# Kernel tuning notes

Hardware: AMD Instinct MI355X
Metric: run time of the kernel (lower is better)

Reference implementation:

```python
import math
import jax
import jax.numpy as jnp
from jax import lax
import numpy as np

D_MODEL = 1024
BATCH = 8
SEQ = 8192
DEPTH = 4

CTX_LEN = 256
GRID_W = 64
ROPE_BASE = 10000.0
NORM_EPS = 1e-6

MLA_HEADS = 6
MLA_NOPE = 64
MLA_ROPE = 32
MLA_QK = MLA_NOPE + MLA_ROPE
MLA_V = 64
MLA_Q_RANK = 384
MLA_KV_RANK = 256
DENSE_BLOCK = 128

S5_GROUPS = 16
S5_GROUP_CH = 16
S5_CH = S5_GROUPS * S5_GROUP_CH
S5_STATE = 64

SWA_HEADS = 6
SWA_KV_HEADS = 2
SWA_HEAD_DIM = 64
SWA_WINDOW = 128
SWA_BLOCK = 128

MIX_W = MLA_HEADS * MLA_V + S5_CH + SWA_HEADS * SWA_HEAD_DIM
IN_SPLITS = (MLA_Q_RANK, MLA_KV_RANK, MLA_ROPE, S5_CH,
             SWA_HEADS * SWA_HEAD_DIM, SWA_KV_HEADS * SWA_HEAD_DIM, SWA_KV_HEADS * SWA_HEAD_DIM)
IN_W = sum(IN_SPLITS)
IN_OFFSETS = tuple(int(o) for o in np.cumsum(IN_SPLITS)[:-1])

D_FF = 2816


F32 = jnp.float32


def rms_norm(x, g):
    xf = x.astype(F32)
    y = xf * lax.rsqrt(jnp.mean(xf * xf, axis=-1, keepdims=True) + NORM_EPS)
    return (y * g.astype(F32)).astype(x.dtype)


def axial_rope_tables(rows, cols, rot_dim):
    n_freq = rot_dim // 4
    inv = ROPE_BASE ** (-jnp.arange(n_freq, dtype=F32) / n_freq)
    ang = jnp.concatenate([rows.astype(F32)[:, None] * inv[None, :],
                           cols.astype(F32)[:, None] * inv[None, :]], axis=-1)
    return jnp.cos(ang), jnp.sin(ang)


def apply_rope(x, tables):
    cos, sin = tables
    cos = cos[None, :, None, :].astype(x.dtype)
    sin = sin[None, :, None, :].astype(x.dtype)
    x1, x2 = jnp.split(x, 2, axis=-1)
    return jnp.concatenate([x1 * cos - x2 * sin, x1 * sin + x2 * cos], axis=-1)


def mla_queries(c_q, g_lora, w_uq, g_qk, rope):
    b, t, _ = c_q.shape
    q = (rms_norm(c_q, g_lora) @ w_uq).reshape(b, t, MLA_HEADS, MLA_QK)
    q = rms_norm(q, g_qk)
    if rope is not None:
        q = jnp.concatenate([q[..., :MLA_NOPE], apply_rope(q[..., MLA_NOPE:], rope)], axis=-1)
    return q


def mla_keys_values(c_kv, k_rope, g_lora, w_ukv, g_qk, rope):
    b, t, _ = c_kv.shape
    kv = (rms_norm(c_kv, g_lora) @ w_ukv).reshape(b, t, MLA_HEADS, MLA_NOPE + MLA_V)
    k_nope, v = kv[..., :MLA_NOPE], kv[..., MLA_NOPE:]
    k_r = jnp.broadcast_to(k_rope[:, :, None, :], (b, t, MLA_HEADS, MLA_ROPE))
    k = rms_norm(jnp.concatenate([k_nope, k_r], axis=-1), g_qk)
    if rope is not None:
        k = jnp.concatenate([k[..., :MLA_NOPE], apply_rope(k[..., MLA_NOPE:], rope)], axis=-1)
    return k, v


def mla_latent_attention(q, k_lat, v_lat, k_ctx, v_ctx):
    b, t, h, _ = q.shape
    keys = jnp.concatenate([k_lat, k_ctx], axis=1)
    vals = jnp.concatenate([v_lat, v_ctx], axis=1)
    n_blk = t // DENSE_BLOCK
    q_blocks = jnp.moveaxis(q.reshape(b, n_blk, DENSE_BLOCK, h, MLA_QK), 1, 0)

    def one_block(qb):
        s = jnp.einsum('bqhd,bkhd->bhqk', qb, keys).astype(F32) * (MLA_QK ** -0.5)
        p = jax.nn.softmax(s, axis=-1).astype(vals.dtype)
        return jnp.einsum('bhqk,bkhd->bqhd', p, vals)

    out = lax.map(one_block, q_blocks)
    return jnp.moveaxis(out, 0, 1).reshape(b, t, h * MLA_V)


def mla_context_attention(q, k, v):
    b, t, h, _ = q.shape
    s = jnp.einsum('bqhd,bkhd->bhqk', q, k).astype(F32) * (MLA_QK ** -0.5)
    p = jax.nn.softmax(s, axis=-1).astype(v.dtype)
    return jnp.einsum('bhqk,bkhd->bqhd', p, v).reshape(b, t, h * MLA_V)


def s5_discretize(a_re, a_im, log_dt, b_re, b_im):
    lam = lax.complex(a_re.astype(F32), a_im.astype(F32))
    dt = jnp.exp(log_dt.astype(F32))[:, None]
    a_bar = jnp.exp(lam * dt)
    b_mat = lax.complex(b_re.astype(F32), b_im.astype(F32))
    b_bar = ((a_bar - 1.0) / lam)[:, :, None] * b_mat
    return a_bar, b_bar


def _linear_recurrence_combine(e1, e2):
    a1, b1 = e1
    a2, b2 = e2
    return a1 * a2, a2[:, None] * b1 + b2


def s5_scan(u, a_bar, b_bar, h0, reverse):
    bu = jnp.einsum('btgh,gph->tbgp', u.astype(jnp.complex64), b_bar)
    if h0 is not None:
        bu = bu.at[-1 if reverse else 0].add(a_bar * h0)
    a = jnp.broadcast_to(a_bar, (bu.shape[0],) + a_bar.shape)
    _, h = lax.associative_scan(_linear_recurrence_combine, (a, bu), reverse=reverse, axis=0)
    return h


def s5_readout(h, c_mat):
    return jnp.real(jnp.einsum('tbgp,ghp->btgh', h, c_mat))


def s5_bidirectional(u_lat, u_ctx, a_re, a_im, log_dt, b_re, b_im, c_re, c_im, d_skip, w_glu, b_glu,
                     need_ctx):
    b, t, _ = u_lat.shape
    n_ctx = u_ctx.shape[1]
    ul = u_lat.astype(F32)
    uc = u_ctx.astype(F32)
    ul_g = ul.reshape(b, t, S5_GROUPS, S5_GROUP_CH)
    uc_g = uc.reshape(b, n_ctx, S5_GROUPS, S5_GROUP_CH)
    d32 = d_skip.astype(F32)
    y_lat = d32 * ul
    y_ctx = d32 * uc if need_ctx else None
    for direction in range(2):
        reverse = direction == 1
        a_bar, b_bar = s5_discretize(a_re[direction], a_im[direction], log_dt[direction],
                                     b_re[direction], b_im[direction])
        c_mat = lax.complex(c_re[direction].astype(F32), c_im[direction].astype(F32))
        h_ctx = s5_scan(uc_g, a_bar, b_bar, None, reverse)
        h0 = h_ctx[0] if reverse else h_ctx[-1]
        h_lat = s5_scan(ul_g, a_bar, b_bar, h0, reverse)
        y_lat = y_lat + s5_readout(h_lat, c_mat).reshape(b, t, S5_CH)
        if need_ctx:
            y_ctx = y_ctx + s5_readout(h_ctx, c_mat).reshape(b, n_ctx, S5_CH)

    def half_glu(y):
        z = jax.nn.gelu(y)
        return z * jax.nn.sigmoid(z @ w_glu.astype(F32) + b_glu.astype(F32))

    out_lat = half_glu(y_lat).astype(u_lat.dtype)
    out_ctx = half_glu(y_ctx).astype(u_ctx.dtype) if need_ctx else None
    return out_lat, out_ctx


def swa_queries(q_raw, g_qk, rope):
    b, t, _ = q_raw.shape
    q = rms_norm(q_raw.reshape(b, t, SWA_HEADS, SWA_HEAD_DIM), g_qk)
    return apply_rope(q, rope) if rope is not None else q


def swa_keys_values(k_raw, v_raw, g_qk, rope):
    b, t, _ = k_raw.shape
    k = rms_norm(k_raw.reshape(b, t, SWA_KV_HEADS, SWA_HEAD_DIM), g_qk)
    if rope is not None:
        k = apply_rope(k, rope)
    return k, v_raw.reshape(b, t, SWA_KV_HEADS, SWA_HEAD_DIM)


def swa_latent_attention(q, k, v, k_ctx, v_ctx, sink):
    b, t, h, d = q.shape
    blk = SWA_BLOCK
    n_blk = t // blk
    rep = h // SWA_KV_HEADS
    n_ctx = k_ctx.shape[1]
    qb = q.reshape(b, n_blk, blk, SWA_KV_HEADS, rep, d)

    def band(z):
        zp = jnp.pad(z, ((0, 0), (blk, blk), (0, 0), (0, 0))).reshape(b, n_blk + 2, blk, SWA_KV_HEADS, d)
        return jnp.concatenate([zp[:, :-2], zp[:, 1:-1], zp[:, 2:]], axis=2)

    kb, vb = band(k), band(v)
    q_pos = jnp.arange(n_blk)[:, None] * blk + jnp.arange(blk)[None, :]
    k_pos = jnp.arange(n_blk)[:, None] * blk - blk + jnp.arange(3 * blk)[None, :]
    rel = k_pos[:, None, :] - q_pos[:, :, None]
    valid = (jnp.abs(rel) <= SWA_WINDOW) & (k_pos[:, None, :] >= 0) & (k_pos[:, None, :] < t)
    scale = d ** -0.5
    s_band = jnp.einsum('bnqgrd,bnkgd->bngrqk', qb, kb).astype(F32) * scale
    s_band = jnp.where(valid[None, :, None, None], s_band, -jnp.inf)
    s_ctx = jnp.einsum('bnqgrd,blgd->bngrql', qb, k_ctx).astype(F32) * scale
    s_sink = jnp.broadcast_to(sink.astype(F32).reshape(SWA_KV_HEADS, rep)[None, None, :, :, None, None],
                              s_ctx.shape[:-1] + (1,))
    p = jax.nn.softmax(jnp.concatenate([s_sink, s_ctx, s_band], axis=-1), axis=-1).astype(v.dtype)
    out = (jnp.einsum('bngrql,blgd->bnqgrd', p[..., 1:1 + n_ctx], v_ctx)
           + jnp.einsum('bngrqk,bnkgd->bnqgrd', p[..., 1 + n_ctx:], vb))
    return out.reshape(b, t, h * d)


def swa_context_attention(q, k, v, sink):
    b, t, h, d = q.shape
    rep = h // SWA_KV_HEADS
    qg = q.reshape(b, t, SWA_KV_HEADS, rep, d)
    s = jnp.einsum('bqgrd,bkgd->bgrqk', qg, k).astype(F32) * (d ** -0.5)
    s_sink = jnp.broadcast_to(sink.astype(F32).reshape(SWA_KV_HEADS, rep)[None, :, :, None, None],
                              s.shape[:-1] + (1,))
    p = jax.nn.softmax(jnp.concatenate([s_sink, s], axis=-1), axis=-1)[..., 1:].astype(v.dtype)
    return jnp.einsum('bgrqk,bkgd->bqgrd', p, v).reshape(b, t, h * d)


def conv_ffn(h, w_up, conv_w, conv_b, w_down):
    u = h @ w_up
    up = jnp.pad(u, ((0, 0), (1, 1), (0, 0)))
    u = up[:, :-2] * conv_w[0] + up[:, 1:-1] * conv_w[1] + up[:, 2:] * conv_w[2] + conv_b
    a, g = jnp.split(u, 2, axis=-1)
    return (jax.nn.silu(g) * a) @ w_down


def setup_inputs(seed: int = 0) -> dict:
    key = jax.random.key(seed)
    keys = iter(jax.random.split(key, 48))

    def nrm(shape, scale):
        return scale * jax.random.normal(next(keys), shape, F32)

    L, D = DEPTH, D_MODEL
    G, P, Hg = S5_GROUPS, S5_STATE, S5_GROUP_CH
    state_idx = jnp.arange(P, dtype=F32)
    return {
        'x': nrm((BATCH, SEQ, D), 1.0),
        'c': nrm((BATCH, D), 1.0),
        'ctx': nrm((BATCH, CTX_LEN, D), 1.0),
        'c_ctx': nrm((D,), 1.0),
        'w_mod': nrm((L, D, 6 * D), 0.5 * D ** -0.5),
        'b_mod': nrm((L, 6 * D), 0.01),
        'norm1': 1.0 + nrm((L, D), 0.1),
        'w_in': nrm((L, D, IN_W), D ** -0.5),
        'mla_q_lora_g': 1.0 + nrm((L, MLA_Q_RANK), 0.1),
        'mla_w_uq': nrm((L, MLA_Q_RANK, MLA_HEADS * MLA_QK), MLA_Q_RANK ** -0.5),
        'mla_kv_lora_g': 1.0 + nrm((L, MLA_KV_RANK), 0.1),
        'mla_w_ukv': nrm((L, MLA_KV_RANK, MLA_HEADS * (MLA_NOPE + MLA_V)), MLA_KV_RANK ** -0.5),
        'mla_q_norm': 1.0 + nrm((L, MLA_QK), 0.1),
        'mla_k_norm': 1.0 + nrm((L, MLA_QK), 0.1),
        's5_a_re': -0.5 + nrm((L, 2, G, P), 0.01),
        's5_a_im': math.pi * state_idx + nrm((L, 2, G, P), 0.01),
        's5_log_dt': jax.random.uniform(next(keys), (L, 2, G), F32, math.log(1e-3), math.log(1e-1)),
# ... rest of the reference not shown
```

## Files before the change

### kernel.hip

```cpp
#include <hip/hip_runtime.h>
#include <hip/hip_cooperative_groups.h>
#include <cstdio>
#include <cstdint>
namespace cg = cooperative_groups;

typedef unsigned short u16;
typedef short bf16x8 __attribute__((ext_vector_type(8)));
typedef short s16x4 __attribute__((ext_vector_type(4)));
typedef float f32x16 __attribute__((ext_vector_type(16)));
typedef float f32x4 __attribute__((ext_vector_type(4)));
typedef float f32x2 __attribute__((ext_vector_type(2)));
typedef unsigned u32x4 __attribute__((ext_vector_type(4)));
typedef unsigned u32x2 __attribute__((ext_vector_type(2)));
typedef __bf16 bf16x2_t __attribute__((ext_vector_type(2)));
#define DI __device__ __forceinline__
#define LAS __attribute__((address_space(3)))

constexpr int DM = 1024, NBATCH = 8, TLAT = 8192, NLAYER = 4, TCTX = 256;
constexpr int MLAT = NBATCH * TLAT, MCTX = NBATCH * TCTX, MTOT = MLAT + MCTX;
constexpr int PROJ_LD = 928, DFF = 2816;
constexpr float EPS = 1e-6f, LOG2E = 1.4426950408889634f;
constexpr int NTHREADS = 512;
constexpr int PITCH = 144;
constexpr int LDS_SCR = 2048;
constexpr int LDS_TOTAL = LDS_SCR + 256 * 528;

constexpr size_t al256(size_t x) { return (x + 255) / 256 * 256; }
constexpr size_t OFF_CTXX = 0;
constexpr size_t OFF_MOD = OFF_CTXX + (size_t)MCTX * DM * 4;
constexpr size_t OFF_ROPE = OFF_MOD + al256((size_t)NLAYER * 9 * 6144 * 4);
constexpr size_t ROPE_COSA = 0, ROPE_SINA = (size_t)TLAT * 16 * 4, ROPE_COSS = 2 * ROPE_SINA, ROPE_SINS = ROPE_COSS + (size_t)TLAT * 32 * 4;
constexpr size_t OFF_S5PW = OFF_ROPE + 2 * (size_t)TLAT * 16 * 4 + 2 * (size_t)TLAT * 32 * 4;
constexpr size_t OFF_S5Q = OFF_S5PW + (size_t)NLAYER * 2 * 16 * 64 * 65 * 16;
constexpr size_t OFF_W = OFF_S5Q + (size_t)NLAYER * 2 * 16 * 64 * 16;
constexpr size_t W_IN = 0, W_OUT = W_IN + (size_t)1664 * 1024, W_UP = W_OUT + (size_t)1024 * 1024, W_DN = W_UP + (size_t)5632 * 1024,
                 W_UQ = W_DN + (size_t)1024 * 2816, W_UKV = W_UQ + (size_t)576 * 384, W_GLU = W_UKV + (size_t)768 * 256, W_LAYER = W_GLU + (size_t)256 * 256;
constexpr size_t OFF_S5T = OFF_W + (size_t)NLAYER * W_LAYER * 2;
constexpr size_t S5_KC = 0, S5_BST = S5_KC + (size_t)16 * 127 * 256, S5_MRD = S5_BST + (size_t)16 * 256 * 1024, S5_LAYER = S5_MRD + (size_t)16 * 1024 * 256;
constexpr size_t OFF_H = OFF_S5T + (size_t)NLAYER * S5_LAYER * 2;
constexpr size_t OFF_MIX = OFF_H + (size_t)MTOT * 1024 * 2;
constexpr size_t OFF_SST = OFF_MIX + (size_t)MTOT * 1024 * 2;
constexpr size_t OFF_HIN = OFF_SST + (size_t)1056 * 16 * 256 * 4;
constexpr size_t OFF_ZB = OFF_HIN + (size_t)1056 * 16 * 256 * 2;
constexpr size_t OFF_BIG = OFF_ZB + (size_t)MTOT * 256 * 2;
constexpr size_t OFF_PROJ = OFF_BIG;
constexpr size_t OFF_QM = OFF_PROJ + (size_t)MTOT * PROJ_LD * 2;
constexpr size_t OFF_KM = OFF_QM + (size_t)MTOT * 576 * 2;
constexpr size_t OFF_VM = OFF_KM + (size_t)MTOT * 576 * 2;
constexpr size_t OFF_QS = OFF_VM + (size_t)MTOT * 384 * 2;
constexpr size_t OFF_KS = OFF_QS + (size_t)MTOT * 384 * 2;
constexpr size_t OFF_VS = OFF_KS + (size_t)MTOT * 128 * 2;
constexpr size_t OFF_END1 = OFF_VS + (size_t)MTOT * 128 * 2;
constexpr size_t OFF_ACT = OFF_BIG;
constexpr size_t OFF_END2 = OFF_ACT + (size_t)MTOT * DFF * 2;
constexpr size_t OFF_ZERO = OFF_END1 > OFF_END2 ? OFF_END1 : OFF_END2;
constexpr size_t WS_NEED = OFF_ZERO + 8192;

struct P {
  const float *x, *c, *ctx, *c_ctx, *w_mod, *b_mod, *norm1, *w_in, *q_lora_g, *w_uq, *kv_lora_g, *w_ukv, *q_norm, *k_norm, *a_re, *a_im, *log_dt, *b_re, *b_im, *c_re,
      *c_im, *s5_d, *w_glu, *b_glu, *sq_norm, *sk_norm, *sink, *w_out, *norm2, *w_up, *conv_w, *conv_b, *w_down;
  float* out;
  char* ws;
};

DI unsigned pk2(float a, float b) { f32x2 v = {a, b}; bf16x2_t r = __builtin_convertvector(v, bf16x2_t); return __builtin_bit_cast(unsigned, r); }
DI float bflo(unsigned w) { return __uint_as_float(w << 16); }
DI float bfhi(unsigned w) { return __uint_as_float(w & 0xffff0000u); }
DI int otid() { int t = threadIdx.x; asm volatile("" : "+v"(t)); return t; }
DI int crow(int r, int hi) { return (r & 3) + 8 * (r >> 2) + 4 * hi; }
DI f32x16 mfma(bf16x8 a, bf16x8 b, f32x16 c) { return __builtin_amdgcn_mfma_f32_32x32x16_bf16(a, b, c, 0, 0, 0); }
DI float ex2(float x) { return __builtin_amdgcn_exp2f(x); }
DI float rcpf_(float x) { return __builtin_amdgcn_rcpf(x); }
DI float xsum32(float v) { auto rr = __builtin_amdgcn_permlane32_swap(__float_as_uint(v), __float_as_uint(v), false, false); return __uint_as_float(rr[0]) + __uint_as_float(rr[1]); }
DI float xmax32(float v) { auto rr = __builtin_amdgcn_permlane32_swap(__float_as_uint(v), __float_as_uint(v), false, false); return fmaxf(__uint_as_float(rr[0]), __uint_as_float(rr[1])); }
DI void st4(u16* p, float a, float b, float c, float d) { u32x2 w = {pk2(a, b), pk2(c, d)}; *(u32x2*)p = w; }
DI float silu_f(float g) { return g * rcpf_(1.f + ex2(-g * LOG2E)); }
DI float sigmoid_f(float g) { return rcpf_(1.f + ex2(-g * LOG2E)); }
DI float gelu_tanh(float x) { const float u = 0.7978845608028654f * (x + 0.044715f * x * x * x); const float th = 1.f - 2.f * rcpf_(1.f + ex2(2.f * LOG2E * u)); return 0.5f * x * (1.f + th); }
DI float* xrow(const P& p, int m) { return m < MLAT ? p.out + (size_t)m * DM : (float*)(p.ws + OFF_CTXX) + (size_t)(m - MLAT) * DM; }
DI int modidx(int m) { return m < MLAT ? (m >> 13) : 8; }
DI const float* modv(const P& p, int l, int mi) { return (const float*)(p.ws + OFF_MOD) + ((size_t)l * 9 + mi) * 6144; }
DI size_t head_row(int m, int h, int H) {
  if (m < MLAT) return ((size_t)((m >> 13) * H + h) << 13) + (m & 8191);
  const int r = m - MLAT; return (size_t)NBATCH * H * TLAT + (size_t)((r >> 8) * H + h) * TCTX + (r & 255);
}
DI u16* wl(const P& p, int l) { return (u16*)(p.ws + OFF_W) + (size_t)l * W_LAYER; }
DI u16* s5t(const P& p, int l) { return (u16*)(p.ws + OFF_S5T) + (size_t)l * S5_LAYER; }
DI int s5_tokbase(int row) { return row < 1024 ? (row >> 7) * TLAT + (row & 127) * 64 : MLAT + ((row - 1024) >> 2) * TCTX + ((row - 1024) & 3) * 64; }

DI int tile_steps(int MT, int NT, int RM, int RN) {
  if (gridDim.x == 256) { const int SM = (MT + RM - 1) / RM, SN = (NT + RN - 1) / RN; return (SM * SN + 7) >> 3; }
  return (MT * NT + gridDim.x - 1) / gridDim.x;
}
DI bool tile_get(int s, int MT, int NT, int RM, int RN, int& mt, int& nt) {
  if (gridDim.x == 256) {
    const int xcd = blockIdx.x & 7, slot = blockIdx.x >> 3; const int SM = (MT + RM - 1) / RM, SN = (NT + RN - 1) / RN;
    const int st = s * 8 + xcd; if (st >= SM * SN) return false;
    mt = (st / SN) * RM + slot % RM; nt = (st % SN) * RN + slot / RM;
    return mt < MT && nt < NT;
  }
  const int it = s * gridDim.x + blockIdx.x; if (it >= MT * NT) return false;
  mt = it / NT; nt = it % NT; return true;
}

struct LdRows {
  const u16* p[4];
  DI u32x4 load(int j, int kc) const { return *(const u32x4*)(p[j] + (size_t)kc * 8); }
};
struct LdS5A {
  const u16* pu[4]; const u16* ph[4];
  DI u32x4 load(int j, int kc) const {
    const u16* q = kc < 128 ? pu[j] + (size_t)(kc >> 1) * PROJ_LD + (kc & 1) * 8 : ph[j] + (kc - 128) * 8;
    return *(const u32x4*)q;
  }
};
struct LdS5B {
  const u16* pk[2]; const u16* pm[2];
  DI u32x4 load(int j, int kc) const {
    const u16* q = kc < 128 ? pk[j] - (kc >> 1) * 256 + (kc & 1) * 8 : pm[j] + (kc - 128) * 8;
    return *(const u32x4*)q;
  }
};

template <int NA, int NB, class AL, class BL>
DI void gemm_issue(int tid, const AL& al, const BL& bl, int nk, u32x4 (&ra0)[NA], u32x4 (&rb0)[NB], u32x4 (&ra1)[NA], u32x4 (&rb1)[NB]) {
  const int lc = tid & 7, k1 = nk > 1 ? 1 : 0;
#pragma unroll
  for (int j = 0; j < NA; ++j) ra0[j] = al.load(j, lc);
#pragma unroll
  for (int j = 0; j < NB; ++j) rb0[j] = bl.load(j, lc);
#pragma unroll
  for (int j = 0; j < NA; ++j) ra1[j] = al.load(j, k1 * 8 + lc);
#pragma unroll
  for (int j = 0; j < NB; ++j) rb1[j] = bl.load(j, k1 * 8 + lc);
}
template <int WM, int WN, int TM, int TN, bool SW = false, class AL, class BL>
DI void gemm_run(int tid, char* lds, const AL& al, const BL& bl, int nk, f32x16 (&acc)[TM][TN], u32x4 (&ra0)[WM * TM / 2], u32x4 (&rb0)[WN * TN / 2], u32x4 (&ra1)[WM * TM / 2], u32x4 (&rb1)[WN * TN / 2]) {
  constexpr int BM = WM * TM * 32, BN = WN * TN * 32, NA = BM / 64, NB = BN / 64;
  constexpr int AB = BM * PITCH, STAGE = (BM + BN) * PITCH;
  const int lane = tid & 63, wid = tid >> 6, r32 = lane & 31, hi = lane >> 5;
  const int wm = wid / WN, wn = wid % WN, lr = tid >> 3, lc = tid & 7;
  char* const wa = lds + lr * PITCH + lc * 16;
  const int aoff = (wm * TM * 32 + r32) * PITCH + hi * 16;
  const int boff = AB + (wn * TN * 32 + r32) * PITCH + hi * 16;
#define GLOAD(RA, RB, KT) do { const int kc_ = (KT) * 8 + lc; _Pragma("unroll") for (int j = 0; j < NA; ++j) RA[j] = al.load(j, kc_); _Pragma("unroll") for (int j = 0; j < NB; ++j) RB[j] = bl.load(j, kc_); } while (0)
#define LWRITE(RA, RB, BUF) do { char* w_ = wa + (BUF) * STAGE; _Pragma("unroll") for (int j = 0; j < NA; ++j) *(u32x4*)(w_ + j * 64 * PITCH) = RA[j]; _Pragma("unroll") for (int j = 0; j < NB; ++j) *(u32x4*)(w_ + AB + j * 64 * PITCH) = RB[j]; } while (0)
#define COMPUTE(BUF, RA, RB, WBUF) do { const char* sb = lds + (BUF) * STAGE; char* w_ = wa + (WBUF) * STAGE; _Pragma("unroll") for (int ks = 0; ks < 4; ++ks) { bf16x8 wf[TN], xf[TM]; \
    _Pragma("unroll") for (int tn = 0; tn < TN; ++tn) wf[tn] = *(const bf16x8*)(sb + boff + tn * 32 * PITCH + ks * 32); \
    _Pragma("unroll") for (int tm = 0; tm < TM; ++tm) xf[tm] = *(const bf16x8*)(sb + aoff + tm * 32 * PITCH + ks * 32); \
    _Pragma("unroll") for (int tm = 0; tm < TM; ++tm) _Pragma("unroll") for (int tn = 0; tn < TN; ++tn) acc[tm][tn] = SW ? mfma(xf[tm], wf[tn], acc[tm][tn]) : mfma(wf[tn], xf[tm], acc[tm][tn]); \
    _Pragma("unroll") for (int j = 0; j < NA; ++j) if (1 + j % 3 == ks) *(u32x4*)(w_ + j * 64 * PITCH) = RA[j]; \
    _Pragma("unroll") for (int j = 0; j < NB; ++j) if (1 + (NA + j) % 3 == ks) *(u32x4*)(w_ + AB + j * 64 * PITCH) = RB[j]; } } while (0)
  const int kl = nk - 1;
  LWRITE(ra0, rb0, 0);
  __syncthreads();
#pragma unroll 1
  for (int kt = 0; kt < nk; kt += 2) {
    GLOAD(ra0, rb0, (kt + 2 < kl ? kt + 2 : kl));
    COMPUTE(0, ra1, rb1, 1);
    __syncthreads();
    if (kt + 1 >= nk) break;
    GLOAD(ra1, rb1, (kt + 3 < kl ? kt + 3 : kl));
    COMPUTE(1, ra0, rb0, 0);
    __syncthreads();
  }
#undef GLOAD
#undef LWRITE
#undef COMPUTE
}
template <int WM, int WN, int TM, int TN, bool SW = false, class AL, class BL>
DI void gemm_main(int tid, char* lds, const AL& al, const BL& bl, int nk, f32x16 (&acc)[TM][TN]) {
  constexpr int NA = WM * TM / 2, NB = WN * TN / 2;
  u32x4 ra0[NA], rb0[NB], ra1[NA], rb1[NB];
  gemm_issue<NA, NB>(tid, al, bl, nk, ra0, rb0, ra1, rb1);
  gemm_run<WM, WN, TM, TN, SW>(tid, lds, al, bl, nk, acc, ra0, rb0, ra1, rb1);
}
DI int tile_next(int s, int ns, int MT, int NT, int RM, int RN, int& mt, int& nt) {
  for (; s < ns; ++s) if (tile_get(s, MT, NT, RM, RN, mt, nt)) return s;
  return -1;
}
template <int TM, int TN> DI void zero_acc(f32x16 (&acc)[TM][TN]) {
#pragma unroll
  for (int a = 0; a < TM; ++a)
#pragma unroll
    for (int b = 0; b < TN; ++b)
#pragma unroll
      for (int r = 0; r < 16; ++r) acc[a][b][r] = 0.f;
}

struct dc { double re, im; };
DI dc cmul(dc a, dc b) { return {a.re * b.re - a.im * b.im, a.re * b.im + a.im * b.re}; }

static __device__ __forceinline__ void phase_pre(const P& p) {
  const int gt = blockIdx.x * NTHREADS + threadIdx.x;
  if (gt < 512) ((u32x4*)(p.ws + OFF_ZERO))[gt] = u32x4{0, 0, 0, 0};
  if (gt < NLAYER * 2 * 16 * 64) {
    const int ldg = gt >> 6;
    const double lre = p.a_re[gt], lim = p.a_im[gt];
    const double dt = exp((double)p.log_dt[ldg]);
    double s, c; sincos(lim * dt, &s, &c);
    const double e = exp(lre * dt);
    const dc a = {e * c, e * s};
    const double den = lre * lre + lim * lim;
    const dc am1 = {a.re - 1.0, a.im};
    const dc q = {(am1.re * lre + am1.im * lim) / den, (am1.im * lre - am1.re * lim) / den};
    dc* pw = (dc*)(p.ws + OFF_S5PW) + (size_t)gt * 65;
    dc r = {1.0, 0.0};
    for (int k = 0; k <= 64; ++k) { pw[k] = r; r = cmul(r, a); }
    ((dc*)(p.ws + OFF_S5Q))[gt] = q;
// ... 676 lines not shown
  }
}

static __device__ __forceinline__ void phase_attn(const P& p, int l, char* lds) {
  if (blockIdx.x < 32) s5_scan_item(p, l, blockIdx.x);
  const int tid = otid();
  const u16* Qm = (const u16*)(p.ws + OFF_QM); const u16* Km = (const u16*)(p.ws + OFF_KM); const u16* Vm = (const u16*)(p.ws + OFF_VM);
  const u16* Qs = (const u16*)(p.ws + OFF_QS); const u16* Ks = (const u16*)(p.ws + OFF_KS); const u16* Vs = (const u16*)(p.ws + OFF_VS);
  u16* mix = (u16*)(p.ws + OFF_MIX);
  constexpr size_t CTX6 = (size_t)NBATCH * 6 * TLAT, CTX2 = (size_t)NBATCH * 2 * TLAT;
  const int nunits = l == NLAYER - 1 ? 3072 : 3168;
  for (int it = blockIdx.x; it < nunits; it += gridDim.x) {
    __syncthreads();
    if (it < 3072) {
      const int u = it < 1536 ? it : it - 1536;
      const int rr = u >> 8, bb = u & 255, bh = rr * 8 + (bb & 7), qb = bb >> 3, b = bh / 6, h = bh % 6, q0 = qb * 256;
      if (it < 1536) {
        const size_t r0 = (size_t)bh * TLAT, c0 = CTX6 + (size_t)bh * TCTX;
        attn_unit<96>(tid, lds, Qm + (r0 + q0) * 96, Km + r0 * 96, Vm + r0 * 64, 128, 0, Km + c0 * 96, Vm + c0 * 64, 4, q0, false, 0.f, 0.f, mix + (size_t)(b * TLAT + q0) * 1024 + h * 64);
      } else {
        const int kvh = h / 3, lo = q0 - 128 < 0 ? 0 : q0 - 128, hi_ = q0 + 384 > TLAT ? TLAT : q0 + 384;
        const size_t r0 = (size_t)(b * 2 + kvh) * TLAT, c0 = CTX2 + (size_t)(b * 2 + kvh) * TCTX;
        attn_unit<64>(tid, lds, Qs + ((size_t)bh * TLAT + q0) * 64, Ks + (r0 + lo) * 64, Vs + (r0 + lo) * 64, (hi_ - lo) >> 6, lo, Ks + c0 * 64, Vs + c0 * 64, 4, q0, true, p.sink[l * 6 + h] * LOG2E, 1.f,
                      mix + (size_t)(b * TLAT + q0) * 1024 + 640 + h * 64);
      }
    } else {
      const int u = it - 3072, ty = u / 48, bh = u % 48, b = bh / 6, h = bh % 6;
      if (ty == 0) {
        const size_t c0 = CTX6 + (size_t)bh * TCTX;
        attn_unit<96>(tid, lds, Qm + c0 * 96, Km + c0 * 96, Vm + c0 * 64, 4, 0, Km, Vm, 0, 0, false, 0.f, 0.f, mix + (size_t)(MLAT + b * TCTX) * 1024 + h * 64);
      } else {
        const int kvh = h / 3; const size_t c0 = CTX2 + (size_t)(b * 2 + kvh) * TCTX;
        attn_unit<64>(tid, lds, Qs + (CTX6 + (size_t)bh * TCTX) * 64, Ks + c0 * 64, Vs + c0 * 64, 4, 0, Ks, Vs, 0, 0, false, p.sink[l * 6 + h] * LOG2E, 1.f, mix + (size_t)(MLAT + b * TCTX) * 1024 + 640 + h * 64);
      }
    }
  }
}

static __device__ __forceinline__ void phase_resid_gemm(const P& p, int l, const u16* A, const u16* W, int ldk, int gate_off, char* lds) {
  const int tid = otid(), lane = tid & 63, wid = tid >> 6, r32 = lane & 31, hi = lane >> 5, wm = wid >> 1, wn = wid & 1, lr = tid >> 3;
  const int MT = l == NLAYER - 1 ? 256 : 264;
  const int ns = tile_steps(MT, 8, 4, 8), nk = ldk >> 6;
  u32x4 ra0[4], rb0[2], ra1[4], rb1[2];
  LdRows al, bl; int mt, nt;
  auto mk = [&](int mt_, int nt_, LdRows& a_, LdRows& b_) {
#pragma unroll
    for (int j = 0; j < 4; ++j) a_.p[j] = A + (size_t)(mt_ * 256 + lr + 64 * j) * ldk;
#pragma unroll
    for (int j = 0; j < 2; ++j) b_.p[j] = W + (size_t)(nt_ * 128 + lr + 64 * j) * ldk;
    b_.p[2] = b_.p[3] = b_.p[0];
  };
  int s = tile_next(0, ns, MT, 8, 4, 8, mt, nt);
  if (s >= 0) { mk(mt, nt, al, bl); gemm_issue<4, 2>(tid, al, bl, nk, ra0, rb0, ra1, rb1); }
  while (s >= 0) {
    f32x16 acc[2][2]; zero_acc(acc);
    __syncthreads();
    gemm_run<4, 2, 2, 2, true>(tid, lds + LDS_SCR, al, bl, nk, acc, ra0, rb0, ra1, rb1);
    int mt2 = 0, nt2 = 0; const int s2 = tile_next(s + 1, ns, MT, 8, 4, 8, mt2, nt2);
    if (s2 >= 0) { mk(mt2, nt2, al, bl); gemm_issue<4, 2>(tid, al, bl, nk, ra0, rb0, ra1, rb1); }
    float* xb = xrow(p, mt * 256); const float* gv = modv(p, l, modidx(mt * 256)) + gate_off;
#pragma unroll
    for (int tn = 0; tn < 2; ++tn) {
      const int n = nt * 128 + wn * 64 + 32 * tn + r32; const float g = gv[n];
      float* xp = xb + (size_t)(wm * 64 + 4 * hi) * DM + n;
      float xv[2][16];
#pragma unroll
      for (int tm = 0; tm < 2; ++tm)
#pragma unroll
        for (int r = 0; r < 16; ++r) xv[tm][r] = xp[(size_t)(32 * tm + (r & 3) + 8 * (r >> 2)) * DM];
#pragma unroll
      for (int tm = 0; tm < 2; ++tm)
#pragma unroll
        for (int r = 0; r < 16; ++r) xp[(size_t)(32 * tm + (r & 3) + 8 * (r >> 2)) * DM] = xv[tm][r] + g * acc[tm][tn][r];
    }
    s = s2; mt = mt2; nt = nt2;
  }
}

static __device__ __forceinline__ void phase_ffn_up(const P& p, int l, char* lds) {
  const int tid = otid(), lane = tid & 63, wid = tid >> 6, r32 = lane & 31, hi = lane >> 5, wm = wid >> 1, wn = wid & 1, lr = tid >> 3;
  const u16* H = (const u16*)(p.ws + OFF_H); const u16* W = wl(p, l) + W_UP; u16* act = (u16*)(p.ws + OFF_ACT);
  const float* cw = p.conv_w + (size_t)l * 3 * 5632; const float* cb = p.conv_b + (size_t)l * 5632;
  char* tile = lds + LDS_SCR;
  const int MEND = l == NLAYER - 1 ? MLAT : MTOT;
  const int RT = (MEND + 253) / 254;
  const int ns = tile_steps(RT, 44, 8, 4);
  u32x4 ra0[4], rb0[2], ra1[4], rb1[2];
  LdRows al, bl; int rt, nt;
  auto mk = [&](int rt_, int nt_, LdRows& a_, LdRows& b_) {
    const int ts_ = 254 * rt_ - 1;
#pragma unroll
    for (int j = 0; j < 4; ++j) { const int tt = ts_ + lr + 64 * j; a_.p[j] = (tt >= 0 && tt < MTOT) ? H + (size_t)tt * 1024 : (const u16*)(p.ws + OFF_ZERO); }
#pragma unroll
    for (int j = 0; j < 2; ++j) b_.p[j] = W + (size_t)(nt_ * 128 + lr + 64 * j) * 1024;
    b_.p[2] = b_.p[3] = b_.p[0];
  };
  int s = tile_next(0, ns, RT, 44, 8, 4, rt, nt);
  if (s >= 0) { mk(rt, nt, al, bl); gemm_issue<4, 2>(tid, al, bl, 16, ra0, rb0, ra1, rb1); }
  while (s >= 0) {
    const int tstart = 254 * rt - 1;
    f32x16 acc[2][2]; zero_acc(acc);
    __syncthreads();
    gemm_run<4, 2, 2, 2>(tid, lds + LDS_SCR, al, bl, 16, acc, ra0, rb0, ra1, rb1);
    int rt2 = 0, nt2 = 0; const int s2 = tile_next(s + 1, ns, RT, 44, 8, 4, rt2, nt2);
    if (s2 >= 0) { mk(rt2, nt2, al, bl); gemm_issue<4, 2>(tid, al, bl, 16, ra0, rb0, ra1, rb1); }
#pragma unroll
    for (int tm = 0; tm < 2; ++tm) {
      char* trow = tile + (wm * 64 + 32 * tm + r32) * 528;
#pragma unroll
      for (int tn = 0; tn < 2; ++tn)
#pragma unroll
        for (int rg = 0; rg < 4; ++rg) { f32x4 v = {acc[tm][tn][4 * rg], acc[tm][tn][4 * rg + 1], acc[tm][tn][4 * rg + 2], acc[tm][tn][4 * rg + 3]}; *(f32x4*)(trow + (wn * 64 + 32 * tn + 8 * rg + 4 * hi) * 4) = v; }
    }
    __syncthreads();
    {
      const int cgp = tid & 7, wn2 = cgp >> 2, j0 = (cgp & 3) * 8;
      const int ca0 = nt * 64 + wn2 * 32 + j0;
      const int lca = (wn2 * 64 + j0) * 4, lcg = lca + 128;
      float wa0[8], wa1[8], wa2[8], ba[8], wg0[8], wg1[8], wg2[8], bg[8];
#pragma unroll
      for (int e = 0; e < 8; ++e) {
        wa0[e] = cw[ca0 + e]; wa1[e] = cw[5632 + ca0 + e]; wa2[e] = cw[2 * 5632 + ca0 + e]; ba[e] = cb[ca0 + e];
        wg0[e] = cw[DFF + ca0 + e]; wg1[e] = cw[5632 + DFF + ca0 + e]; wg2[e] = cw[2 * 5632 + DFF + ca0 + e]; bg[e] = cb[DFF + ca0 + e];
      }
#pragma unroll
      for (int jj = 0; jj < 4; ++jj) {
        const int r = (tid >> 3) + 64 * jj, tt = tstart + r;
        if (r >= 1 && r <= 254 && tt < MEND) {
          const int pos = tt < MLAT ? (tt & (TLAT - 1)) : ((tt - MLAT) & (TCTX - 1)), slen = tt < MLAT ? TLAT : TCTX;
          const float fm = pos == 0 ? 0.f : 1.f, fp = pos == slen - 1 ? 0.f : 1.f;
          const char* rp = tile + r * 528;
          float o[8];
#pragma unroll
          for (int hf = 0; hf < 2; ++hf) {
            const f32x4 am = *(const f32x4*)(rp - 528 + lca + hf * 16), a0 = *(const f32x4*)(rp + lca + hf * 16), ap = *(const f32x4*)(rp + 528 + lca + hf * 16);
            const f32x4 gm = *(const f32x4*)(rp - 528 + lcg + hf * 16), g0 = *(const f32x4*)(rp + lcg + hf * 16), gp = *(const f32x4*)(rp + 528 + lcg + hf * 16);
#pragma unroll
            for (int e = 0; e < 4; ++e) {
              const int q = hf * 4 + e;
              const float ua = wa0[q] * (fm * am[e]) + wa1[q] * a0[e] + wa2[q] * (fp * ap[e]) + ba[q];
              const float ug = wg0[q] * (fm * gm[e]) + wg1[q] * g0[e] + wg2[q] * (fp * gp[e]) + bg[q];
              o[q] = silu_f(ug) * ua;
            }
          }
          u32x4 w = {pk2(o[0], o[1]), pk2(o[2], o[3]), pk2(o[4], o[5]), pk2(o[6], o[7])};
          *(u32x4*)(act + (size_t)tt * DFF + ca0) = w;
        }
      }
    }
    s = s2; rt = rt2; nt = nt2;
  }
}

__global__ void __launch_bounds__(NTHREADS) fwd_kernel(P p) {
  extern __shared__ __attribute__((aligned(16))) char lds[];
  cg::grid_group grid = cg::this_grid();
  phase_pre(p);
  grid.sync();
  phase0(p, lds);
  grid.sync();
  for (int l = 0; l < NLAYER; ++l) {
    phase_norm(p, l, 0);
    grid.sync();
    phase_inproj(p, l, lds);
    grid.sync();
    phase_mla_prep(p, l, lds);
    phase_s5_states(p, l, lds);
    grid.sync();
    phase_attn(p, l, lds);
    grid.sync();
    phase_s5_out(p, l, lds);
    grid.sync();
    phase_glu(p, l, lds);
    grid.sync();
    phase_resid_gemm(p, l, (const u16*)(p.ws + OFF_MIX), wl(p, l) + W_OUT, 1024, 2048, lds);
    grid.sync();
    phase_norm(p, l, 1);
    grid.sync();
    phase_ffn_up(p, l, lds);
    grid.sync();
    phase_resid_gemm(p, l, (const u16*)(p.ws + OFF_ACT), wl(p, l) + W_DN, DFF, 5120, lds);
    grid.sync();
  }
}

extern "C" void kernel_launch(void* const* d_in, const int* in_sizes, int n_in, void* d_out, int out_size, void* d_ws, size_t ws_size, hipStream_t stream) {
  static int grid_blocks = 0;
  if (!grid_blocks) {
    if (ws_size < WS_NEED) { fprintf(stderr, "kernel_launch: workspace too small: %zu < %zu\n", ws_size, (size_t)WS_NEED); return; }
    if (hipFuncSetAttribute((const void*)fwd_kernel, hipFuncAttributeMaxDynamicSharedMemorySize, LDS_TOTAL) != hipSuccess) { fprintf(stderr, "kernel_launch: LDS attribute failed\n"); return; }
    int dev = 0, cus = 0, per_cu = 0;
    hipGetDevice(&dev);
    hipDeviceGetAttribute(&cus, hipDeviceAttributeMultiprocessorCount, dev);
    hipOccupancyMaxActiveBlocksPerMultiprocessor(&per_cu, fwd_kernel, NTHREADS, LDS_TOTAL);
    if (per_cu < 1) { fprintf(stderr, "kernel_launch: occupancy 0\n"); return; }
    grid_blocks = cus;
  }
  P p{};
  const float** fp = (const float**)&p;
  for (int i = 0; i < 33; ++i) fp[i] = (const float*)d_in[i];
  p.out = (float*)d_out; p.ws = (char*)d_ws;
  void* args[] = {&p};
  hipError_t e = hipLaunchCooperativeKernel((void*)fwd_kernel, dim3(grid_blocks), dim3(NTHREADS), args, LDS_TOTAL, stream);
  if (e != hipSuccess) fprintf(stderr, "cooperative launch failed: %s (grid %d)\n", hipGetErrorString(e), grid_blocks);
}
```

Baseline: 18.46 ms.

## Replace cooperative grid.sync with hierarchical per-XCD atomic barrier

Replaces most cooperative-groups grid syncs in the persistent layer loop with a custom two-level barrier. Blocks first arrive on a counter for their own XCD, and one leader per XCD then arrives on a top-level counter, so fewer atomics contend on a single global address. The barrier state is zeroed with a memset before each launch. The spin loops carry timeout escape hatches, and the first barrier discovers the per-XCD block counts, which adds complexity and a risk of hangs or broken ordering.

```diff
diff --git a/kernel.hip b/kernel.hip
--- a/kernel.hip
+++ b/kernel.hip
@@ -23,7 +23,8 @@
 constexpr int NTHREADS = 512;
 constexpr int PITCH = 144;
 constexpr int LDS_SCR = 2048;
-constexpr int LDS_TOTAL = LDS_SCR + 256 * 528;
+constexpr int LDS_FRONT = 256;
+constexpr int LDS_TOTAL = LDS_FRONT + LDS_SCR + 256 * 528;
 
 constexpr size_t al256(size_t x) { return (x + 255) / 256 * 256; }
 constexpr size_t OFF_CTXX = 0;
@@ -54,7 +55,8 @@
 constexpr size_t OFF_ACT = OFF_BIG;
 constexpr size_t OFF_END2 = OFF_ACT + (size_t)MTOT * DFF * 2;
 constexpr size_t OFF_ZERO = OFF_END1 > OFF_END2 ? OFF_END1 : OFF_END2;
-constexpr size_t WS_NEED = OFF_ZERO + 8192;
+constexpr size_t OFF_BAR = OFF_ZERO + 8192;
+constexpr size_t WS_NEED = OFF_BAR + 16384;
 
 struct P {
   const float *x, *c, *ctx, *c_ctx, *w_mod, *b_mod, *norm1, *w_in, *q_lora_g, *w_uq, *kv_lora_g, *w_ukv, *q_norm, *k_norm, *a_re, *a_im, *log_dt, *b_re, *b_im, *c_re,
@@ -1037,35 +1039,100 @@
   }
 }
 
+#define XB_TMO      128
+#define XB_XCNT(j)  (256  + 64 * (j))
+#define XB_XSUB(j)  (1280 + 64 * (j))
+#define XB_XGEN(j)  (2304 + 64 * (j))
+#define XB_TOP      3328
+#define XB_TOPGEN   3392
+#define XCD_BAR_WORDS 3456
+#define XB_SPIN_CAP (1u << 24)
+DI unsigned xb_ld(unsigned* p) { return __hip_atomic_load(p, __ATOMIC_RELAXED, __HIP_MEMORY_SCOPE_AGENT); }
+DI unsigned xb_add(unsigned* p, unsigned v) { return __hip_atomic_fetch_add(p, v, __ATOMIC_RELAXED, __HIP_MEMORY_SCOPE_AGENT); }
+DI unsigned xb_xcc_id() { return (unsigned)__builtin_amdgcn_s_getreg((3 << 11) | 20) & 0xFu; }
+#define XB_SPIN(cond, bar) do { unsigned _sp = 0; while (cond) { __builtin_amdgcn_s_sleep(1); \
+    if ((++_sp & 255u) == 0u) { if (xb_ld(&(bar)[XB_TMO])) break; if (_sp > XB_SPIN_CAP) { atomicAdd(&(bar)[XB_TMO], 1u); break; } } } } while (0)
+struct XcdBarrier { unsigned* bar; unsigned x; volatile LAS unsigned* st; };
+DI XcdBarrier xcd_barrier_post(unsigned* bar, volatile LAS unsigned* st) {
+  XcdBarrier b; b.bar = bar; b.x = xb_xcc_id(); b.st = st;
+  if (threadIdx.x == 0) (void)xb_add(&bar[XB_XCNT(b.x)], 1u);
+  return b;
+}
+DI void xcd_barrier_complete(unsigned* bar, unsigned x, unsigned& nloc, unsigned& nx) {
+  const unsigned G = gridDim.x * gridDim.y * gridDim.z;
+  unsigned sum, cnt, mine, sp = 0u;
+  for (;;) {
+    sum = 0u; cnt = 0u; mine = 0u;
+#pragma unroll
+    for (unsigned j = 0; j < 16; ++j) { const unsigned c = xb_ld(&bar[XB_XCNT(j)]); sum += c; cnt += (c > 0u) ? 1u : 0u; mine = (j == x) ? c : mine; }
+    if (sum == G) break;
+    __builtin_amdgcn_s_sleep(1);
+    if ((++sp & 255u) == 0u) { if (xb_ld(&bar[XB_TMO])) break; if (sp > XB_SPIN_CAP) { atomicAdd(&bar[XB_TMO], 1u); break; } }
+  }
+  nloc = mine > 0u ? mine : 1u; nx = cnt > 0u ? cnt : 1u;
+}
+DI void xcd_barrier(const XcdBarrier& b) {
+  asm volatile("s_waitcnt vmcnt(0)" ::: "memory");
+  __syncthreads();
+  if (threadIdx.x == 0) {
+    unsigned* bar = b.bar;
+    __builtin_amdgcn_s_waitcnt(0);
+    unsigned nloc = b.st[0], nx = b.st[1];
+    if (nloc == 0u) { xcd_barrier_complete(bar, b.x, nloc, nx); b.st[0] = nloc; b.st[1] = nx; }
+    const unsigned old = xb_add(&bar[XB_XSUB(b.x)], 1u);
+    const unsigned gen = old / nloc;
+    if (old + 1u == (gen + 1u) * nloc) {
+      __builtin_amdgcn_fence(__ATOMIC_RELEASE, "agent");
+      asm volatile("s_waitcnt vmcnt(0)" ::: "memory");
+      const unsigned og = xb_add(&bar[XB_TOP], 1u);
+      const unsigned tg = og / nx;
+      if (og + 1u == (tg + 1u) * nx) xb_add(&bar[XB_TOPGEN], 1u);
+      else XB_SPIN(xb_ld(&bar[XB_TOPGEN]) == tg, bar);
+      __builtin_amdgcn_fence(__ATOMIC_ACQUIRE, "agent");
+      xb_add(&bar[XB_XGEN(b.x)], 1u);
+      asm volatile("s_waitcnt vmcnt(0)" ::: "memory");
+    } else {
+      XB_SPIN(xb_ld(&bar[XB_XGEN(b.x)]) == gen, bar);
+      __builtin_amdgcn_fence(__ATOMIC_ACQUIRE, "agent");
+      asm volatile("s_waitcnt vmcnt(0)" ::: "memory");
+    }
+  }
+  __syncthreads();
+}
+
 __global__ void __launch_bounds__(NTHREADS) fwd_kernel(P p) {
-  extern __shared__ __attribute__((aligned(16))) char lds[];
+  extern __shared__ __attribute__((aligned(16))) char lds_raw[];
+  char* lds = lds_raw + LDS_FRONT;
   cg::grid_group grid = cg::this_grid();
+  if (threadIdx.x == 0) *(u32x4*)lds_raw = u32x4{0u, 0u, 0u, 0u};
+  __syncthreads();
+  const XcdBarrier xb = xcd_barrier_post((unsigned*)(p.ws + OFF_BAR), (volatile LAS unsigned*)lds_raw);
   phase_pre(p);
   grid.sync();
   phase0(p, lds);
-  grid.sync();
+  xcd_barrier(xb);
   for (int l = 0; l < NLAYER; ++l) {
     phase_norm(p, l, 0);
-    grid.sync();
+    xcd_barrier(xb);
     phase_inproj(p, l, lds);
-    grid.sync();
+    xcd_barrier(xb);
     phase_mla_prep(p, l, lds);
     phase_s5_states(p, l, lds);
-    grid.sync();
+    xcd_barrier(xb);
     phase_attn(p, l, lds);
-    grid.sync();
+    xcd_barrier(xb);
     phase_s5_out(p, l, lds);
-    grid.sync();
+    xcd_barrier(xb);
     phase_glu(p, l, lds);
-    grid.sync();
+    xcd_barrier(xb);
     phase_resid_gemm(p, l, (const u16*)(p.ws + OFF_MIX), wl(p, l) + W_OUT, 1024, 2048, lds);
-    grid.sync();
+    xcd_barrier(xb);
     phase_norm(p, l, 1);
-    grid.sync();
+    xcd_barrier(xb);
     phase_ffn_up(p, l, lds);
-    grid.sync();
+    xcd_barrier(xb);
     phase_resid_gemm(p, l, (const u16*)(p.ws + OFF_ACT), wl(p, l) + W_DN, DFF, 5120, lds);
-    grid.sync();
+    xcd_barrier(xb);
   }
 }
 
@@ -1085,6 +1152,7 @@
   const float** fp = (const float**)&p;
   for (int i = 0; i < 33; ++i) fp[i] = (const float*)d_in[i];
   p.out = (float*)d_out; p.ws = (char*)d_ws;
+  (void)hipMemsetAsync((char*)d_ws + OFF_BAR, 0, XCD_BAR_WORDS * 4, stream);
   void* args[] = {&p};
   hipError_t e = hipLaunchCooperativeKernel((void*)fwd_kernel, dim3(grid_blocks), dim3(NTHREADS), args, LDS_TOTAL, stream);
   if (e != hipSuccess) fprintf(stderr, "cooperative launch failed: %s (grid %d)\n", hipGetErrorString(e), grid_blocks);
```

After: 17.77 ms. 1.04x faster.
